# Performance work log

Measured on AMD Instinct MI355X. Metric: run time of the kernel, lower is better.

## Reference

```python
"""Hybrid streaming-encoder trunk: DEPTH layers, each a single adaLN-conditioned,
pre-RMSNormed mixer sub-layer. Two parallel token-mixer branches (short gated
causal convolution, differential attention with QK-norm + rotary under a
block-causal chunk mask) read the same normalised input. Each branch has a
Mamba-style SiLU gate path and is projected to D_MODEL. The branches are merged
by per-channel sigmoid gates computed from the input, followed by one output
projection and an adaLN-gated residual add.

Inputs:  x (BATCH, SEQ, D_MODEL) float32, c (BATCH, D_MODEL) float32,
         per-layer parameters stacked on a leading DEPTH axis.
Output:  (BATCH, SEQ, D_MODEL)
"""
import math
import jax, jax.numpy as jnp
from jax import lax

D_MODEL = 2048
BATCH = 1
SEQ = 8192
DEPTH = 4

CHUNK = 64
Q_BLOCK = 128
D_CONV = 1024
CONV_WIDTH = 3
N_HEADS = 8
HEAD_DIM = 64
V_DIM = 2 * HEAD_DIM
D_ATTN = N_HEADS * V_DIM
ROPE_THETA = 10000.0
EPS = 1e-6
LAMBDA_STD = 0.1
D_IN = 4 * D_CONV + 4 * D_ATTN + 2 * D_MODEL


def rms_norm(x, g):
    xf = x.astype(jnp.float32)
    y = xf * lax.rsqrt(jnp.mean(xf * xf, axis=-1, keepdims=True) + EPS)
    return (y * g.astype(jnp.float32)).astype(x.dtype)


def split_columns(p, sizes):
    outs, start = [], 0
    for s in sizes:
        outs.append(p[..., start:start + s])
        start += s
    return outs


def rope(x, pos):
    half = HEAD_DIM // 2
    inv = ROPE_THETA ** (-jnp.arange(half, dtype=jnp.float32) / half)
    ang = pos.astype(jnp.float32)[:, None] * inv[None, :]
    cos = jnp.cos(ang)[None, :, None, None, :]
    sin = jnp.sin(ang)[None, :, None, None, :]
    xf = x.astype(jnp.float32)
    x1, x2 = xf[..., :half], xf[..., half:]
    out = jnp.concatenate([x1 * cos - x2 * sin, x2 * cos + x1 * sin], axis=-1)
    return out.astype(x.dtype)


def short_conv_branch(u, b_gate, c_gate, z, conv_w, w_out):
    v = c_gate * u
    y = lax.conv_general_dilated(
        v, conv_w[:, None, :], window_strides=(1,),
        padding=((CONV_WIDTH - 1, 0),),
        dimension_numbers=("NWC", "WIO", "NWC"),
        feature_group_count=D_CONV)
    return (b_gate * y * jax.nn.silu(z)) @ w_out


def diff_attention(q, k, v, lam, lambda_init, subln_g):
    bsz, seq = q.shape[0], q.shape[1]
    scale = HEAD_DIM ** -0.5
    k_chunk = jnp.arange(seq) // CHUNK

    def block(i):
        start = i * Q_BLOCK
        qb = lax.dynamic_slice_in_dim(q, start, Q_BLOCK, axis=1)
        s = jnp.einsum("bqhcd,bkhcd->bhcqk", qb, k,
                       preferred_element_type=jnp.float32) * scale
        q_chunk = (start + jnp.arange(Q_BLOCK)) // CHUNK
        mask = k_chunk[None, :] <= q_chunk[:, None]
        s = jnp.where(mask, s, -jnp.inf)
        p = jax.nn.softmax(s, axis=-1)
        a = p[:, :, 0] - lam * p[:, :, 1]
        return jnp.einsum("bhqk,bkhe->bqhe", a.astype(v.dtype), v)

    out = lax.map(block, jnp.arange(seq // Q_BLOCK))
    out = jnp.moveaxis(out, 0, 1).reshape(bsz, seq, N_HEADS, V_DIM)
    out = rms_norm(out, subln_g) * (1.0 - lambda_init)
    return out.reshape(bsz, seq, D_ATTN)


def setup_inputs(seed: int = 0) -> dict:
    key = jax.random.key(seed)
    ks = jax.random.split(key, 18)
    f32 = jnp.float32
    n = lambda k, shape, s: jax.random.normal(k, shape, f32) * s
    return {
        "x": n(ks[0], (BATCH, SEQ, D_MODEL), 1.0),
        "c": n(ks[1], (BATCH, D_MODEL), 1.0),
        "ada_w": n(ks[2], (DEPTH, D_MODEL, 3 * D_MODEL), D_MODEL ** -0.5),
        "ada_b": n(ks[3], (DEPTH, 3 * D_MODEL), 0.01),
        "norm_g": 1.0 + n(ks[4], (DEPTH, D_MODEL), 0.01),
        "w_in": n(ks[5], (DEPTH, D_MODEL, D_IN), D_MODEL ** -0.5),
        "conv_w": n(ks[6], (DEPTH, CONV_WIDTH, D_CONV), CONV_WIDTH ** -0.5),
        "w_conv_out": n(ks[7], (DEPTH, D_CONV, D_MODEL), D_CONV ** -0.5),
        "q_norm_g": 1.0 + n(ks[8], (DEPTH, HEAD_DIM), 0.01),
        "k_norm_g": 1.0 + n(ks[9], (DEPTH, HEAD_DIM), 0.01),
        "lam_q1": n(ks[10], (DEPTH, HEAD_DIM), LAMBDA_STD),
        "lam_k1": n(ks[11], (DEPTH, HEAD_DIM), LAMBDA_STD),
        "lam_q2": n(ks[12], (DEPTH, HEAD_DIM), LAMBDA_STD),
        "lam_k2": n(ks[13], (DEPTH, HEAD_DIM), LAMBDA_STD),
        "subln_g": 1.0 + n(ks[14], (DEPTH, V_DIM), 0.01),
        "w_attn_out": n(ks[15], (DEPTH, D_ATTN, D_MODEL), D_ATTN ** -0.5),
        "w_o": n(ks[16], (DEPTH, D_MODEL, D_MODEL), D_MODEL ** -0.5),
    }


def reference(x, c, ada_w, ada_b, norm_g, w_in, conv_w, w_conv_out, q_norm_g, k_norm_g,
              lam_q1, lam_k1, lam_q2, lam_k2, subln_g, w_attn_out, w_o):
    bsz, seq = x.shape[0], x.shape[1]
    pos = jnp.arange(seq)
    c_act = jax.nn.silu(c)
    sizes = [D_CONV] * 4 + [D_ATTN] * 4 + [D_MODEL] * 2
    for l in range(DEPTH):
        mod = c_act @ ada_w[l] + ada_b[l]
        shift, scale, gate = jnp.split(mod, 3, axis=-1)
        h = rms_norm(x, norm_g[l]) * (1.0 + scale[:, None, :]) + shift[:, None, :]

        proj = h @ w_in[l]
        u, bg, cg, za, q, k, v, zb, ga, gb = split_columns(proj, sizes)

        y_conv = short_conv_branch(u, bg, cg, za, conv_w[l], w_conv_out[l])

        q = rope(rms_norm(q.reshape(bsz, seq, N_HEADS, 2, HEAD_DIM), q_norm_g[l]), pos)
        k = rope(rms_norm(k.reshape(bsz, seq, N_HEADS, 2, HEAD_DIM), k_norm_g[l]), pos)
        v = v.reshape(bsz, seq, N_HEADS, V_DIM)
        lambda_init = 0.8 - 0.6 * math.exp(-0.3 * l)
        lam = (jnp.exp(jnp.sum(lam_q1[l].astype(jnp.float32) * lam_k1[l].astype(jnp.float32)))
               - jnp.exp(jnp.sum(lam_q2[l].astype(jnp.float32) * lam_k2[l].astype(jnp.float32)))
               + lambda_init)
        o_attn = diff_attention(q, k, v, lam, lambda_init, subln_g[l])
        y_attn = (o_attn * jax.nn.silu(zb)) @ w_attn_out[l]

        merged = jax.nn.sigmoid(ga) * y_conv + jax.nn.sigmoid(gb) * y_attn
        x = x + gate[:, None, :] * (merged @ w_o[l])
    return x
```

## Files before the change

kernel.hip:

```cpp
#include <hip/hip_runtime.h>
#include <hip/hip_cooperative_groups.h>
#include <cstdio>
#include <cstdint>
namespace cg = cooperative_groups;
#ifndef REP_PRO
#define REP_PRO 1
#endif
#ifndef REP_NORM
#define REP_NORM 1
#endif
#ifndef REP_INPROJ
#define REP_INPROJ 1
#endif
#ifndef REP_ATT
#define REP_ATT 1
#endif
#ifndef REP_MERGE
#define REP_MERGE 1
#endif
#ifndef MK_MULTI
#define MK_MULTI 0
#endif
namespace pg8 {
#define PG8_LAS __attribute__((address_space(3)))
// ... 78 lines not shown
                    *(u32x4*)(out + (size_t)row * 1024 + colbase + 32) = pack8(oh0 * sc, oh1 * sc); }
        } else if (pn < 32) {
            const bool zb = pn >= 28; const int jt = (pn - 24) & 3; bf16_t* out = zb ? ZB : V; const int col = jt * 256 + wc * 32 + 8 * fq;
#pragma unroll
            for (int ai = 0; ai < 2; ++ai)
#pragma unroll
                for (int m = 0; m < 4; ++m) { const int row = row0 + ai * HALF + m * 16;
#pragma unroll
                    for (int bj = 0; bj < 2; ++bj) { f32x4 a0 = acc[ai][bj][m][0], a1 = acc[ai][bj][m][1];
                        if (zb) {
#pragma unroll
                            for (int j = 0; j < 4; ++j) { a0[j] = silu_f(a0[j]); a1[j] = silu_f(a1[j]); } }
                        *(u32x4*)(out + (size_t)row * 1024 + col + bj * HALF) = pack8(a0, a1); } }
        } else {
            const int jt = pn - 32; const int col = jt * 128 + wc * 32 + 8 * fq;
#pragma unroll
            for (int ai = 0; ai < 2; ++ai)
#pragma unroll
                for (int m = 0; m < 4; ++m) { const int row = row0 + ai * HALF + m * 16;
                    f32x4 r0, r1, s0, s1;
#pragma unroll
                    for (int n = 0; n < 2; ++n)
#pragma unroll
                        for (int j = 0; j < 4; ++j) { const float a = acc[ai][0][m][n][j], b = acc[ai][1][m][n][j];
                            const float ea = fexp2(-a * L2E), eb = fexp2(-b * L2E); const float sb = frcp(1.0f + eb), r = frcp(1.0f + ea);
                            if (n == 0) { r0[j] = r; s0[j] = sb; } else { r1[j] = r; s1[j] = sb; } }
                    *(u32x4*)(R + (size_t)row * 2048 + col) = pack8(r0, r1);
                    *(u32x4*)(SB + (size_t)row * 2048 + col) = pack8(s0, s1); }
        }
    }
};
struct Merge1Epi {
    static constexpr bool PERM = true, AFTER_DRAIN = false;
    const bf16_t* SA; float* T;
    __device__ __forceinline__ void operator()(const f32x4 (&acc)[2][2][4][2], const Unit& u, int wr, int wc, int fr, int fq) const {
        const int row0 = u.pm * BM + wr * 64 + fr, col0 = u.pn * BM + wc * 32 + 8 * fq;
#pragma unroll
        for (int ai = 0; ai < 2; ++ai)
#pragma unroll
            for (int m = 0; m < 4; ++m) {
#pragma unroll
                for (int bj = 0; bj < 2; ++bj) { const size_t off = (size_t)(row0 + ai * HALF + m * 16) * 2048 + col0 + bj * HALF; const u32x4 w = *(const u32x4*)(SA + off);
                    *(f32x4*)(T + off) = acc[ai][bj][m][0] * (f32x4){bf_lo(w.x), bf_hi(w.x), bf_lo(w.y), bf_hi(w.y)}; *(f32x4*)(T + off + 4) = acc[ai][bj][m][1] * (f32x4){bf_lo(w.z), bf_hi(w.z), bf_lo(w.w), bf_hi(w.w)}; }
                if (m & 1) asm volatile("" ::: "memory"); }
    }
};
struct Merge2Epi {
    static constexpr bool PERM = true, AFTER_DRAIN = false;
    const bf16_t* SB; const float* T; bf16_t* O;
    __device__ __forceinline__ void operator()(const f32x4 (&acc)[2][2][4][2], const Unit& u, int wr, int wc, int fr, int fq) const {
        const int row0 = u.pm * BM + wr * 64 + fr, col0 = u.pn * BM + wc * 32 + 8 * fq;
#pragma unroll
        for (int ai = 0; ai < 2; ++ai)
#pragma unroll
            for (int m = 0; m < 4; ++m) {
#pragma unroll
                for (int bj = 0; bj < 2; ++bj) { const size_t off = (size_t)(row0 + ai * HALF + m * 16) * 2048 + col0 + bj * HALF; const u32x4 w = *(const u32x4*)(SB + off);
                    const f32x4 t0 = *(const f32x4*)(T + off), t1 = *(const f32x4*)(T + off + 4);
                    const f32x4 a0 = t0 + acc[ai][bj][m][0] * (f32x4){bf_lo(w.x), bf_hi(w.x), bf_lo(w.y), bf_hi(w.y)}, a1 = t1 + acc[ai][bj][m][1] * (f32x4){bf_lo(w.z), bf_hi(w.z), bf_lo(w.w), bf_hi(w.w)};
                    *(u32x4*)(O + off) = pack8(a0, a1); }
                if (m & 1) asm volatile("" ::: "memory"); }
    }
};
struct ResEpi {
    static constexpr bool PERM = false, AFTER_DRAIN = false;
    const float* xin; float* xout; const float* gate;
    __device__ __forceinline__ void operator()(const f32x4 (&acc)[2][2][4][2], const Unit& u, int wr, int wc, int fr, int fq) const {
        const int row0 = u.pm * BM + wr * 64 + fr, col0 = u.pn * BM + wc * 32 + 4 * fq;
        f32x4 gv[2][2];
#pragma unroll
        for (int bj = 0; bj < 2; ++bj)
#pragma unroll
            for (int n = 0; n < 2; ++n) gv[bj][n] = *(const f32x4*)(gate + col0 + bj * HALF + n * 16);
#pragma unroll
        for (int ai = 0; ai < 2; ++ai)
#pragma unroll
            for (int m = 0; m < 4; ++m) { const size_t off = (size_t)(row0 + ai * HALF + m * 16) * 2048 + col0;
#pragma unroll
                for (int bj = 0; bj < 2; ++bj)
#pragma unroll
                    for (int n = 0; n < 2; ++n) { const f32x4 xi = *(const f32x4*)(xin + off + bj * HALF + n * 16);
                        *(f32x4*)(xout + off + bj * HALF + n * 16) = xi + gv[bj][n] * acc[ai][bj][m][n]; } }
    }
};
template <class Epi, class Sched, bool ALIGN_EPI = false, bool SP2 = false>
__device__ __forceinline__ void gemm_phase(PG8_LAS unsigned char* lds, const Gemm g, const Sched& S, const Epi& E) {
    int tid_ = threadIdx.x; asm volatile("" : "+v"(tid_));
    const int tid = tid_, wid = __builtin_amdgcn_readfirstlane(tid >> 6), lane = tid & 63, wr = wid >> 2, wc = wid & 3, fr = lane & 15, fq = lane >> 4;
    const int K = g.K, nt = K / BK;
    unsigned voffA[2], voffB[2];
#pragma unroll
// ... 110 lines not shown
#undef PG8_SCHED
}
}
constexpr int S_ = 8192, D_ = 2048, DIN = 12288, DEPTH = 4;
constexpr size_t MiB = 1u << 20;
constexpr size_t WS_CTL = 3 * MiB, CTL_BYTES = 65536;
constexpr size_t WS_MOD = 0, WS_ROPE = 1 * MiB, WS_WIN = 4 * MiB, WS_WOUT = 196 * MiB, WS_WO = 228 * MiB, WS_H = 260 * MiB, WS_Q = 292 * MiB, WS_K = 308 * MiB, WS_V = 324 * MiB,
                 WS_VG = 340 * MiB, WS_GG = 356 * MiB, WS_ZB = 372 * MiB, WS_R = 388 * MiB, WS_SB = 420 * MiB, WS_YCAT = 452 * MiB, WS_MG = 484 * MiB, WS_X = 516 * MiB, WS_T = 580 * MiB, WS_END = 644 * MiB;
constexpr int LDS_BYTES = 147456;
#define LAS __attribute__((address_space(3)))
typedef unsigned short bf16;
typedef unsigned v4u __attribute__((ext_vector_type(4)));
typedef unsigned v2u __attribute__((ext_vector_type(2)));
typedef float f32x4 __attribute__((ext_vector_type(4)));
typedef float f32x16 __attribute__((ext_vector_type(16)));
typedef short bf16x8 __attribute__((ext_vector_type(8)));
typedef short s16x4 __attribute__((ext_vector_type(4)));
using pg8::cvt_pk_bf16; using pg8::bf_lo; using pg8::bf_hi; using pg8::fexp2; using pg8::frcp; using pg8::L2E;

struct Args { const float* in[17]; float* out; unsigned char* ws; int ph_lo, ph_hi; };

__device__ __forceinline__ float wave_sum(float v) {
#pragma unroll
    for (int o = 1; o < 64; o <<= 1) v += __shfl_xor(v, o);
    return v;
}
__device__ __forceinline__ int map_in(int n0) {
    if (n0 < 4096) { const int seg = n0 >> 10, ch = n0 & 1023; const int tile = ((seg & 1) ? 8 : 0) + (ch >> 7); return tile * 256 + ((seg >> 1) ? 128 : 0) + (ch & 127); }
    if (n0 < 6144) { const int isk = n0 >= 5120, e = n0 - (isk ? 5120 : 4096), g = e >> 6, d = e & 63; return (16 + 4 * isk + (g >> 2)) * 256 + 128 * (d >> 5) + 32 * (g & 3) + (d & 31); }
    if (n0 < 8192) return n0;
    { const int isb = n0 >= 10240, j = n0 - (isb ? 10240 : 8192); return (32 + (j >> 7)) * 256 + 128 * isb + (j & 127); }
}
__device__ __forceinline__ void transpose_item(const float* W, int N, bf16* WT, int ldd, int koff, int k0, int n0, int drow0, LAS float* scr, int lane) {
#pragma unroll 8
    for (int i = 0; i < 32; ++i) { const int kk = 2 * i + (lane >> 5); scr[kk * 33 + (lane & 31)] = W[(size_t)(k0 + kk) * N + n0 + (lane & 31)]; }
    asm volatile("s_waitcnt lgkmcnt(0)" ::: "memory");
    const int c = lane & 7;
#pragma unroll
    for (int j = 0; j < 4; ++j) { const int n = (lane >> 3) + 8 * j; const LAS float* s = scr + (8 * c) * 33 + n;
        v4u o; o.x = cvt_pk_bf16(s[0 * 33], s[1 * 33]); o.y = cvt_pk_bf16(s[2 * 33], s[3 * 33]); o.z = cvt_pk_bf16(s[4 * 33], s[5 * 33]); o.w = cvt_pk_bf16(s[6 * 33], s[7 * 33]);
        *(v4u*)(WT + (size_t)(drow0 + n) * ldd + koff + k0 + 8 * c) = o; }
    asm volatile("s_waitcnt lgkmcnt(0)" ::: "memory");
}
__device__ __forceinline__ void prologue(const Args& a, LAS unsigned char* lds, int tid, int lane, int wave) {
    unsigned char* ws = a.ws;
    if (blockIdx.x < 192 || gridDim.x < 192) {
        LAS float* cact = (LAS float*)lds; LAS float* red = (LAS float*)(lds + 8192);
        for (int i = tid; i < D_; i += 512) { const float v = a.in[1][i]; cact[i] = pg8::silu_f(v); }
        __syncthreads();
        for (int cgi = blockIdx.x; cgi < 192; cgi += gridDim.x) {
            const int l = cgi / 48, col0 = (cgi % 48) * 128 + 2 * lane;
            const float* w = a.in[2] + (size_t)l * D_ * 6144 + col0; float s0 = 0.f, s1 = 0.f;
#pragma unroll 8
            for (int k = wave * 256; k < wave * 256 + 256; ++k) { const float2 v = *(const float2*)(w + (size_t)k * 6144); const float cv = cact[k]; s0 += cv * v.x; s1 += cv * v.y; }
            red[wave * 128 + 2 * lane] = s0; red[wave * 128 + 2 * lane + 1] = s1;
            __syncthreads();
            if (tid < 128) { float s = a.in[3][l * 6144 + (cgi % 48) * 128 + tid];
#pragma unroll
                for (int w8 = 0; w8 < 8; ++w8) s += red[w8 * 128 + tid];
                ((float*)(ws + WS_MOD))[l * 6144 + (cgi % 48) * 128 + tid] = s; }
            __syncthreads();
        }
    }
    for (int e = blockIdx.x * 512 + tid; e < S_ * 32; e += gridDim.x * 512) {
        const int pos = e >> 5, i = e & 31; const float inv = exp2f(-(float)i * (13.287712379549449f / 32.0f)); const float ang = (float)pos * inv;
        const double rev = (double)ang * 0.15915494309189535; const float fr = (float)(rev - floor(rev));
        ((float2*)(ws + WS_ROPE))[e] = make_float2(__builtin_amdgcn_cosf(fr), __builtin_amdgcn_sinf(fr));
    }
    LAS float* scr = (LAS float*)(lds + wave * 16384);
    const int gw = blockIdx.x * 8 + wave, NGW = gridDim.x * 8;
    constexpr int I_IN = 32 * 384, I_C = 16 * 64, I_A = 16 * 64, I_O = 32 * 64, I_L = I_IN + I_C + I_A + I_O;
    for (int it = gw; it < DEPTH * I_L; it += NGW) {
        const int l = it / I_L; int r = it % I_L;
        if (r < I_IN) { const int kb = r / 384, nb = r % 384; transpose_item(a.in[5] + (size_t)l * D_ * DIN, DIN, (bf16*)(ws + WS_WIN) + (size_t)l * DIN * D_, D_, 0, 64 * kb, 32 * nb, map_in(32 * nb), scr, lane); continue; } r -= I_IN;
        if (r < I_C) { const int kb = r / 64, nb = r % 64; transpose_item(a.in[7] + (size_t)l * 1024 * D_, D_, (bf16*)(ws + WS_WOUT) + (size_t)l * D_ * D_, 1024, 0, 64 * kb, 32 * nb, 32 * nb, scr, lane); continue; } r -= I_C;
        if (r < I_A) { const int kb = r / 64, nb = r % 64; transpose_item(a.in[15] + (size_t)l * 1024 * D_, D_, (bf16*)(ws + WS_WOUT) + (size_t)l * D_ * D_ + (size_t)D_ * 1024, 1024, 0, 64 * kb, 32 * nb, 32 * nb, scr, lane); continue; } r -= I_A;
        { const int kb = r / 64, nb = r % 64; transpose_item(a.in[16] + (size_t)l * D_ * D_, D_, (bf16*)(ws + WS_WO) + (size_t)l * D_ * D_, D_, 0, 64 * kb, 32 * nb, 32 * nb, scr, lane); }
    }
}
__device__ __forceinline__ void norm_phase(const float* x, const float* g, const float* mod, bf16* H, int lane, int wave) {
    const int gw = blockIdx.x * 8 + wave, NGW = gridDim.x * 8;
    for (int row = gw; row < S_; row += NGW) {
        const f32x4* xr = (const f32x4*)(x + (size_t)row * D_) + lane; f32x4 v[8]; float s = 0.f;
#pragma unroll
        for (int j = 0; j < 8; ++j) { v[j] = xr[64 * j]; s += (v[j].x * v[j].x + v[j].y * v[j].y) + (v[j].z * v[j].z + v[j].w * v[j].w); }
        const float rinv = __builtin_amdgcn_rsqf(wave_sum(s) * (1.0f / D_) + 1e-6f);
        v2u* o8 = (v2u*)(H + (size_t)row * D_) + lane;
#pragma unroll
        for (int j = 0; j < 8; ++j) { const int col = 4 * lane + 256 * j; const f32x4 gg = *(const f32x4*)(g + col), sh = *(const f32x4*)(mod + col), sc = *(const f32x4*)(mod + 2048 + col);
            const f32x4 y = v[j] * rinv * gg * (sc + 1.0f) + sh; v2u w; w.x = cvt_pk_bf16(y.x, y.y); w.y = cvt_pk_bf16(y.z, y.w); o8[64 * j] = w; }
    }
}
__device__ __forceinline__ void conv_phase(const bf16* VG, const bf16* GG, const float* cw, bf16* YCAT, int tid) {
    for (int item = blockIdx.x * 512 + tid; item < 1024 * 128; item += gridDim.x * 512) {
        const int cgp = item & 127, rg = item >> 7, ch = cgp * 8, t0 = rg * 8;
        float w0[8], w1[8], w2[8], v0[8], v1[8];
#pragma unroll
        for (int j = 0; j < 8; ++j) { w0[j] = cw[ch + j]; w1[j] = cw[1024 + ch + j]; w2[j] = cw[2048 + ch + j]; v0[j] = 0.f; v1[j] = 0.f; }
        if (t0 > 0) { const v4u a = *(const v4u*)(VG + (size_t)(t0 - 2) * 1024 + ch), b = *(const v4u*)(VG + (size_t)(t0 - 1) * 1024 + ch);
            v0[0] = bf_lo(a.x); v0[1] = bf_hi(a.x); v0[2] = bf_lo(a.y); v0[3] = bf_hi(a.y); v0[4] = bf_lo(a.z); v0[5] = bf_hi(a.z); v0[6] = bf_lo(a.w); v0[7] = bf_hi(a.w);
            v1[0] = bf_lo(b.x); v1[1] = bf_hi(b.x); v1[2] = bf_lo(b.y); v1[3] = bf_hi(b.y); v1[4] = bf_lo(b.z); v1[5] = bf_hi(b.z); v1[6] = bf_lo(b.w); v1[7] = bf_hi(b.w); }
#pragma unroll
        for (int i = 0; i < 8; ++i) { const v4u a = *(const v4u*)(VG + (size_t)(t0 + i) * 1024 + ch), gq = *(const v4u*)(GG + (size_t)(t0 + i) * 1024 + ch);
            float v2[8], gv[8], y[8];
            v2[0] = bf_lo(a.x); v2[1] = bf_hi(a.x); v2[2] = bf_lo(a.y); v2[3] = bf_hi(a.y); v2[4] = bf_lo(a.z); v2[5] = bf_hi(a.z); v2[6] = bf_lo(a.w); v2[7] = bf_hi(a.w);
            gv[0] = bf_lo(gq.x); gv[1] = bf_hi(gq.x); gv[2] = bf_lo(gq.y); gv[3] = bf_hi(gq.y); gv[4] = bf_lo(gq.z); gv[5] = bf_hi(gq.z); gv[6] = bf_lo(gq.w); gv[7] = bf_hi(gq.w);
#pragma unroll
            for (int j = 0; j < 8; ++j) { y[j] = gv[j] * (w0[j] * v0[j] + w1[j] * v1[j] + w2[j] * v2[j]); v0[j] = v1[j]; v1[j] = v2[j]; }
            v4u o; o.x = cvt_pk_bf16(y[0], y[1]); o.y = cvt_pk_bf16(y[2], y[3]); o.z = cvt_pk_bf16(y[4], y[5]); o.w = cvt_pk_bf16(y[6], y[7]);
            *(v4u*)(YCAT + (size_t)(t0 + i) * 1024 + ch) = o; }
    }
}
namespace att {
constexpr int KS = 144, VS = 320, KT_BYTES = 2 * 64 * KS, VT_BYTES = 64 * VS, BUF = KT_BYTES + VT_BYTES;
constexpr float THR = 8.0f;
__device__ __forceinline__ int crow(int r, int hi) { return (r & 3) + 8 * (r >> 2) + 4 * hi; }
__device__ __forceinline__ s16x4 vtr(const LAS unsigned char* p) { return __builtin_bit_cast(s16x4, __builtin_amdgcn_ds_read_tr16_b64_v4i16((LAS s16x4*)p)); }
__device__ __forceinline__ void unit(LAS unsigned char* lds, const bf16* Q, const bf16* K, const bf16* V, const bf16* ZB, bf16* YCAT, const float* subg, float lam, float oscale, int h, int qb, int tid, int lane, int w) {
    const int c = w >> 2, wq = w & 3, r32 = lane & 31, hi = lane >> 5;
    const int q0 = 128 * qb + 32 * wq, NT = 2 * qb + 2, ntw = (q0 >> 6) + 1;
    bf16x8 qf[4];
    { const bf16* qp = Q + (size_t)(q0 + r32) * 1024 + 128 * h + 64 * c + 8 * hi;
#pragma unroll
      for (int ks = 0; ks < 4; ++ks) qf[ks] = *(const bf16x8*)(qp + 16 * ks); }
    const int key_s = tid >> 4, ch_s = tid & 15;
    const bf16* kg = K + (size_t)key_s * 1024 + 128 * h + ch_s * 8; const bf16* vg = V + (size_t)key_s * 1024 + 128 * h + ch_s * 8;
    const int kdst = (ch_s >> 3) * 64 * KS + key_s * KS + (ch_s & 7) * 16, vdst = KT_BYTES + key_s * VS + ch_s * 16;
    v4u kr[2], vr[2];
#define ATT_LOAD(t) do { _Pragma("unroll") for (int i_ = 0; i_ < 2; ++i_) { kr[i_] = *(const v4u*)(kg + (size_t)(64 * (t) + 32 * i_) * 1024); vr[i_] = *(const v4u*)(vg + (size_t)(64 * (t) + 32 * i_) * 1024); } } while (0)
#define ATT_STORE(b) do { _Pragma("unroll") for (int i_ = 0; i_ < 2; ++i_) { *(LAS v4u*)(lds + (b) * BUF + kdst + 32 * i_ * KS) = kr[i_]; *(LAS v4u*)(lds + (b) * BUF + vdst + 32 * i_ * VS) = vr[i_]; } } while (0)
    ATT_LOAD(0); ATT_STORE(0);
    f32x16 o[4];
#pragma unroll
    for (int b = 0; b < 4; ++b) o[b] = f32x16{};
    float mref = -1e30f, l = 0.f;
    const int kfo = c * 64 * KS + r32 * KS + hi * 16;
    const int vfo = KT_BYTES + (4 * hi + ((lane & 15) >> 2)) * VS + (16 * ((lane >> 4) & 1) + 4 * (lane & 3)) * 2;
    for (int t = 0; t < NT; ++t) {
        __syncthreads();
        if (t + 1 < NT) ATT_LOAD(t + 1);
        if (t < ntw) {
            const LAS unsigned char* kb = lds + (t & 1) * BUF + kfo; const LAS unsigned char* vb = lds + (t & 1) * BUF + vfo;
            f32x16 p0 = f32x16{}, p1 = f32x16{};
#pragma unroll
            for (int ks = 0; ks < 4; ++ks) { const bf16x8 a0 = *(const LAS bf16x8*)(kb + ks * 32), a1 = *(const LAS bf16x8*)(kb + 32 * KS + ks * 32);
                p0 = __builtin_amdgcn_mfma_f32_32x32x16_bf16(a0, qf[ks], p0, 0, 0, 0); p1 = __builtin_amdgcn_mfma_f32_32x32x16_bf16(a1, qf[ks], p1, 0, 0, 0); }
            float rm = fmaxf(p0[0], p1[0]);
#pragma unroll
            for (int r = 1; r < 16; ++r) rm = fmaxf(rm, fmaxf(p0[r], p1[r]));
            rm = fmaxf(rm, __shfl_xor(rm, 32));
            if (__any(rm > mref + THR)) { const float mn = fmaxf(mref, rm); const float al = fexp2(mref - mn); mref = mn; l *= al;
#pragma unroll
                for (int b = 0; b < 4; ++b) o[b] *= al; }
            float ls = 0.f;
#pragma unroll
            for (int r = 0; r < 16; ++r) { p0[r] = fexp2(p0[r] - mref); p1[r] = fexp2(p1[r] - mref); ls += p0[r] + p1[r]; }
            l += ls;
            bf16x8 pw[4];
#pragma unroll
            for (int s = 0; s < 4; ++s) { v4u u_;
                if (s < 2) { u_.x = cvt_pk_bf16(p0[8 * s], p0[8 * s + 1]); u_.y = cvt_pk_bf16(p0[8 * s + 2], p0[8 * s + 3]); u_.z = cvt_pk_bf16(p0[8 * s + 4], p0[8 * s + 5]); u_.w = cvt_pk_bf16(p0[8 * s + 6], p0[8 * s + 7]); }
                else { const int s2 = s - 2; u_.x = cvt_pk_bf16(p1[8 * s2], p1[8 * s2 + 1]); u_.y = cvt_pk_bf16(p1[8 * s2 + 2], p1[8 * s2 + 3]); u_.z = cvt_pk_bf16(p1[8 * s2 + 4], p1[8 * s2 + 5]); u_.w = cvt_pk_bf16(p1[8 * s2 + 6], p1[8 * s2 + 7]); }
                pw[s] = __builtin_bit_cast(bf16x8, u_); }
#pragma unroll
            for (int s = 0; s < 4; ++s)
#pragma unroll
                for (int b = 0; b < 4; ++b) { const s16x4 lo = vtr(vb + s * 16 * VS + b * 64), hh = vtr(vb + s * 16 * VS + 8 * VS + b * 64);
                    const bf16x8 vf = (bf16x8){lo[0], lo[1], lo[2], lo[3], hh[0], hh[1], hh[2], hh[3]};
                    o[b] = __builtin_amdgcn_mfma_f32_32x32x16_bf16(vf, pw[s], o[b], 0, 0, 0); }
        }
        if (t + 1 < NT) ATT_STORE((t + 1) & 1);
    }
#undef ATT_LOAD
#undef ATT_STORE
    __syncthreads();
    l += __shfl_xor(l, 32); const float inv = 1.0f / l;
    LAS float* ex = (LAS float*)lds + wq * 4096;
    if (c == 1) {
#pragma unroll
        for (int b = 0; b < 4; ++b)
#pragma unroll
            for (int r = 0; r < 16; ++r) ex[(32 * b + crow(r, hi)) * 32 + r32] = o[b][r] * inv;
    }
    __syncthreads();
    if (c == 0) {
        float ss = 0.f;
#pragma unroll
        for (int b = 0; b < 4; ++b)
#pragma unroll
            for (int r = 0; r < 16; ++r) { const float v = o[b][r] * inv - lam * ex[(32 * b + crow(r, hi)) * 32 + r32]; o[b][r] = v; ss += v * v; }
        ss += __shfl_xor(ss, 32);
        const float rn = __builtin_amdgcn_rsqf(ss * (1.0f / 128.0f) + 1e-6f) * oscale;
        const int row = q0 + r32;
#pragma unroll
        for (int b = 0; b < 4; ++b)
#pragma unroll
            for (int g = 0; g < 4; ++g) { const int dv = 32 * b + 8 * g + 4 * hi;
                const v2u z = *(const v2u*)(ZB + (size_t)row * 1024 + 128 * h + dv); const f32x4 sg = *(const f32x4*)(subg + dv);
                v2u wv; wv.x = cvt_pk_bf16(o[b][4 * g] * rn * sg.x * bf_lo(z.x), o[b][4 * g + 1] * rn * sg.y * bf_hi(z.x)); wv.y = cvt_pk_bf16(o[b][4 * g + 2] * rn * sg.z * bf_lo(z.y), o[b][4 * g + 3] * rn * sg.w * bf_hi(z.y));
                *(v2u*)(YCAT + (size_t)S_ * 1024 + (size_t)row * 1024 + 128 * h + dv) = wv; }
    }
    __syncthreads();
}
}

#define XB_TMO      128
#define XB_XCNT(j)  (256  + 64 * (j))
#define XB_XSUB(j)  (1280 + 64 * (j))
#define XB_XGEN(j)  (2304 + 64 * (j))
// ... 84 lines not shown
    bf16* ZB = (bf16*)(ws + WS_ZB); bf16* Rb = (bf16*)(ws + WS_R); bf16* SBb = (bf16*)(ws + WS_SB); bf16* YC = (bf16*)(ws + WS_YCAT); bf16* MG = (bf16*)(ws + WS_MG); float* XW = (float*)(ws + WS_X);
    for (int l = 0; l < DEPTH; ++l) {
        const int pb = 1 + 5 * l;
        const float* mod = (const float*)(ws + WS_MOD) + l * 6144;
        const float* xin = (l == 0) ? args.in[0] : XW; float* xout = (l == DEPTH - 1) ? args.out : XW;
#ifndef NO_NORM
        RELAUNDER();
        if (IN(pb)) for (int rep_ = 0; rep_ < REP_NORM; ++rep_) norm_phase(xin, args.in[4] + l * D_, mod, Hb, lane, wave);
#endif
        SEAM(pb);
        if (IN(pb + 1)) {
            pg8::Gemm g{Hb, (const bf16*)(ws + WS_WIN) + (size_t)l * DIN * D_, S_, DIN, D_}; pg8::StaticOrder S; S.init(S_, DIN, gridDim.x, (int)blockIdx.x);
            pg8::InProjEpi E{Qb, Kb, Vb, VG, GG, ZB, Rb, SBb, args.in[8] + l * 64, args.in[9] + l * 64, (const float*)(ws + WS_ROPE), 0.125f * L2E};
#ifndef NO_INPROJ
            for (int rep_ = 0; rep_ < REP_INPROJ; ++rep_) pg8::gemm_phase<pg8::InProjEpi, pg8::StaticOrder, true, true>(lds, g, S, E);
#endif
        }
        SEAM(pb + 1);
        if (IN(pb + 2)) { RELAUNDER();
#ifndef NO_CONV
            conv_phase(VG, GG, args.in[6] + l * 3 * 1024, YC, tid);
#endif
            const float s1 = wave_sum(args.in[10][l * 64 + lane] * args.in[11][l * 64 + lane]), s2 = wave_sum(args.in[12][l * 64 + lane] * args.in[13][l * 64 + lane]);
            const float linit = 0.8f - 0.6f * expf(-0.3f * (float)l); const float lam = expf(s1) - expf(s2) + linit;
#ifndef NO_ATT
            for (int rep_ = 0; rep_ < REP_ATT; ++rep_)
            for (int pr = blockIdx.x; pr < 256; pr += gridDim.x) { const int h = pr & 7, pi = pr >> 3;
                att::unit(lds, Qb, Kb, Vb, ZB, YC, args.in[14] + l * 128, lam, 1.0f - linit, h, 63 - pi, tid, lane, wave);
                att::unit(lds, Qb, Kb, Vb, ZB, YC, args.in[14] + l * 128, lam, 1.0f - linit, h, pi, tid, lane, wave); }
#endif
        }
        SEAM(pb + 2);
        if (IN(pb + 3)) {
            pg8::StaticOrder S; S.init(S_, D_, gridDim.x, (int)blockIdx.x); float* Tb = (float*)(ws + WS_T);
#ifndef NO_MERGE
            for (int rep_ = 0; rep_ < REP_MERGE; ++rep_) {
            { pg8::Gemm g{YC, (const bf16*)(ws + WS_WOUT) + (size_t)l * D_ * D_, S_, D_, 1024}; pg8::Merge1Epi E{Rb, Tb};
              pg8::gemm_phase<pg8::Merge1Epi, pg8::StaticOrder, true, true>(lds, g, S, E); }
            { pg8::Gemm g{YC + (size_t)S_ * 1024, (const bf16*)(ws + WS_WOUT) + (size_t)l * D_ * D_ + (size_t)D_ * 1024, S_, D_, 1024}; pg8::Merge2Epi E{SBb, Tb, MG};
              pg8::gemm_phase<pg8::Merge2Epi, pg8::StaticOrder, true, true>(lds, g, S, E); }
            }
#endif
        }
        SEAM(pb + 3);
        if (IN(pb + 4)) {
            pg8::Gemm g{MG, (const bf16*)(ws + WS_WO) + (size_t)l * D_ * D_, S_, D_, D_}; pg8::StaticOrder S; S.init(S_, D_, gridDim.x, (int)blockIdx.x);
            pg8::ResEpi E{xin, xout, mod + 4096};
#ifndef NO_RES
            pg8::gemm_phase<pg8::ResEpi, pg8::StaticOrder, true, true>(lds, g, S, E);
#endif
        }
        SEAM(pb + 4);
    }
#undef IN
#undef SEAM
}
constexpr int N_PHASES = 1 + 5 * DEPTH;

extern "C" void kernel_launch(void* const* d_in, const int* in_sizes, int n_in, void* d_out, int out_size, void* d_ws, size_t ws_size, hipStream_t stream) {
    static int grid = 0;
    if (grid == 0) {
        if (n_in != 17 || out_size != S_ * D_ || ws_size < WS_END) { fprintf(stderr, "kernel_launch: unexpected shapes (n_in %d out %d ws %zu)\n", n_in, out_size, ws_size); grid = -1; return; }
        int dev = 0, cus = 0, per_cu = 0;
        hipGetDevice(&dev); hipDeviceGetAttribute(&cus, hipDeviceAttributeMultiprocessorCount, dev);
        if (hipFuncSetAttribute((const void*)mega_fwd, hipFuncAttributeMaxDynamicSharedMemorySize, LDS_BYTES) != hipSuccess) { fprintf(stderr, "kernel_launch: hipFuncSetAttribute failed\n"); grid = -1; return; }
        if (hipOccupancyMaxActiveBlocksPerMultiprocessor(&per_cu, (const void*)mega_fwd, 512, LDS_BYTES) != hipSuccess || per_cu < 1) { fprintf(stderr, "kernel_launch: occupancy query says %d\n", per_cu); per_cu = 1; }
        (void)hipGetLastError();
// ... 18 lines not shown
```

Before: 3.880 ms.

## Software-pipeline attention QK/PV, bf16 merge temp, vectorize transpose and norm

The attention unit is restructured so the QK^T MFMAs for the next key tile are interleaved with the softmax exp and PV MFMAs of the current tile. K and V now use separate double buffers with K prefetched two tiles ahead, and the first tile initialises the running max. The lazy-rescale threshold is raised, and a zero-reference fast path skips the max subtraction. Separately, the merge temporary between the two output GEMMs is stored as bf16 instead of fp32, the weight transpose uses vectorised nontemporal loads, and the norm phase processes two rows per wave. The bf16 temporary loses precision, and a larger rescale threshold risks fp overflow or precision loss in the exp accumulations.

```diff
diff --git a/kernel.hip b/kernel.hip
--- a/kernel.hip
+++ b/kernel.hip
@@ -134,7 +134,7 @@
 };
 struct Merge1Epi {
     static constexpr bool PERM = true, AFTER_DRAIN = false;
-    const bf16_t* SA; float* T;
+    const bf16_t* SA; bf16_t* T;
     __device__ __forceinline__ void operator()(const f32x4 (&acc)[2][2][4][2], const Unit& u, int wr, int wc, int fr, int fq) const {
         const int row0 = u.pm * BM + wr * 64 + fr, col0 = u.pn * BM + wc * 32 + 8 * fq;
 #pragma unroll
@@ -143,13 +143,13 @@
             for (int m = 0; m < 4; ++m) {
 #pragma unroll
                 for (int bj = 0; bj < 2; ++bj) { const size_t off = (size_t)(row0 + ai * HALF + m * 16) * 2048 + col0 + bj * HALF; const u32x4 w = *(const u32x4*)(SA + off);
-                    *(f32x4*)(T + off) = acc[ai][bj][m][0] * (f32x4){bf_lo(w.x), bf_hi(w.x), bf_lo(w.y), bf_hi(w.y)}; *(f32x4*)(T + off + 4) = acc[ai][bj][m][1] * (f32x4){bf_lo(w.z), bf_hi(w.z), bf_lo(w.w), bf_hi(w.w)}; }
+                    *(u32x4*)(T + off) = pack8(acc[ai][bj][m][0] * (f32x4){bf_lo(w.x), bf_hi(w.x), bf_lo(w.y), bf_hi(w.y)}, acc[ai][bj][m][1] * (f32x4){bf_lo(w.z), bf_hi(w.z), bf_lo(w.w), bf_hi(w.w)}); }
                 if (m & 1) asm volatile("" ::: "memory"); }
     }
 };
 struct Merge2Epi {
     static constexpr bool PERM = true, AFTER_DRAIN = false;
-    const bf16_t* SB; const float* T; bf16_t* O;
+    const bf16_t* SB; const bf16_t* T; bf16_t* O;
     __device__ __forceinline__ void operator()(const f32x4 (&acc)[2][2][4][2], const Unit& u, int wr, int wc, int fr, int fq) const {
         const int row0 = u.pm * BM + wr * 64 + fr, col0 = u.pn * BM + wc * 32 + 8 * fq;
 #pragma unroll
@@ -158,7 +158,7 @@
             for (int m = 0; m < 4; ++m) {
 #pragma unroll
                 for (int bj = 0; bj < 2; ++bj) { const size_t off = (size_t)(row0 + ai * HALF + m * 16) * 2048 + col0 + bj * HALF; const u32x4 w = *(const u32x4*)(SB + off);
-                    const f32x4 t0 = *(const f32x4*)(T + off), t1 = *(const f32x4*)(T + off + 4);
+                    const u32x4 tw = *(const u32x4*)(T + off); const f32x4 t0 = (f32x4){bf_lo(tw.x), bf_hi(tw.x), bf_lo(tw.y), bf_hi(tw.y)}, t1 = (f32x4){bf_lo(tw.z), bf_hi(tw.z), bf_lo(tw.w), bf_hi(tw.w)};
                     const f32x4 a0 = t0 + acc[ai][bj][m][0] * (f32x4){bf_lo(w.x), bf_hi(w.x), bf_lo(w.y), bf_hi(w.y)}, a1 = t1 + acc[ai][bj][m][1] * (f32x4){bf_lo(w.z), bf_hi(w.z), bf_lo(w.w), bf_hi(w.w)};
                     *(u32x4*)(O + off) = pack8(a0, a1); }
                 if (m & 1) asm volatile("" ::: "memory"); }
@@ -335,8 +335,13 @@
     { const int isb = n0 >= 10240, j = n0 - (isb ? 10240 : 8192); return (32 + (j >> 7)) * 256 + 128 * isb + (j & 127); }
 }
 __device__ __forceinline__ void transpose_item(const float* W, int N, bf16* WT, int ldd, int koff, int k0, int n0, int drow0, LAS float* scr, int lane) {
-#pragma unroll 8
-    for (int i = 0; i < 32; ++i) { const int kk = 2 * i + (lane >> 5); scr[kk * 33 + (lane & 31)] = W[(size_t)(k0 + kk) * N + n0 + (lane & 31)]; }
+    {
+        f32x4 v[8]; const float* src = W + (size_t)(k0 + (lane >> 3)) * N + n0 + 4 * (lane & 7);
+#pragma unroll
+        for (int i = 0; i < 8; ++i) v[i] = __builtin_nontemporal_load((const f32x4*)(src + (size_t)(8 * i) * N));
+#pragma unroll
+        for (int i = 0; i < 8; ++i) { LAS float* d = scr + (8 * i + (lane >> 3)) * 33 + 4 * (lane & 7); d[0] = v[i].x; d[1] = v[i].y; d[2] = v[i].z; d[3] = v[i].w; }
+    }
     asm volatile("s_waitcnt lgkmcnt(0)" ::: "memory");
     const int c = lane & 7;
 #pragma unroll
@@ -383,15 +388,21 @@
 }
 __device__ __forceinline__ void norm_phase(const float* x, const float* g, const float* mod, bf16* H, int lane, int wave) {
     const int gw = blockIdx.x * 8 + wave, NGW = gridDim.x * 8;
-    for (int row = gw; row < S_; row += NGW) {
-        const f32x4* xr = (const f32x4*)(x + (size_t)row * D_) + lane; f32x4 v[8]; float s = 0.f;
-#pragma unroll
-        for (int j = 0; j < 8; ++j) { v[j] = xr[64 * j]; s += (v[j].x * v[j].x + v[j].y * v[j].y) + (v[j].z * v[j].z + v[j].w * v[j].w); }
-        const float rinv = __builtin_amdgcn_rsqf(wave_sum(s) * (1.0f / D_) + 1e-6f);
-        v2u* o8 = (v2u*)(H + (size_t)row * D_) + lane;
+    for (int row = gw; row < S_; row += 2 * NGW) {
+        const int row2 = row + NGW; const bool has2 = row2 < S_;
+        const f32x4* xr = (const f32x4*)(x + (size_t)row * D_) + lane; const f32x4* xr2 = (const f32x4*)(x + (size_t)(has2 ? row2 : row) * D_) + lane;
+        f32x4 v[8], u[8]; float s = 0.f, s2 = 0.f;
+#pragma unroll
+        for (int j = 0; j < 8; ++j) { v[j] = xr[64 * j]; u[j] = xr2[64 * j]; }
+#pragma unroll
+        for (int j = 0; j < 8; ++j) { s += (v[j].x * v[j].x + v[j].y * v[j].y) + (v[j].z * v[j].z + v[j].w * v[j].w); s2 += (u[j].x * u[j].x + u[j].y * u[j].y) + (u[j].z * u[j].z + u[j].w * u[j].w); }
+        const float rinv = __builtin_amdgcn_rsqf(wave_sum(s) * (1.0f / D_) + 1e-6f), rinv2 = __builtin_amdgcn_rsqf(wave_sum(s2) * (1.0f / D_) + 1e-6f);
+        v2u* o8 = (v2u*)(H + (size_t)row * D_) + lane; v2u* o82 = (v2u*)(H + (size_t)row2 * D_) + lane;
 #pragma unroll
         for (int j = 0; j < 8; ++j) { const int col = 4 * lane + 256 * j; const f32x4 gg = *(const f32x4*)(g + col), sh = *(const f32x4*)(mod + col), sc = *(const f32x4*)(mod + 2048 + col);
-            const f32x4 y = v[j] * rinv * gg * (sc + 1.0f) + sh; v2u w; w.x = cvt_pk_bf16(y.x, y.y); w.y = cvt_pk_bf16(y.z, y.w); o8[64 * j] = w; }
+            const f32x4 gs = gg * (sc + 1.0f);
+            const f32x4 y = v[j] * rinv * gs + sh; v2u w; w.x = cvt_pk_bf16(y.x, y.y); w.y = cvt_pk_bf16(y.z, y.w); o8[64 * j] = w;
+            if (has2) { const f32x4 y2 = u[j] * rinv2 * gs + sh; v2u w2; w2.x = cvt_pk_bf16(y2.x, y2.y); w2.y = cvt_pk_bf16(y2.z, y2.w); o82[64 * j] = w2; } }
     }
 }
 __device__ __forceinline__ void conv_phase(const bf16* VG, const bf16* GG, const float* cw, bf16* YCAT, int tid) {
@@ -416,68 +427,89 @@
 }
 namespace att {
 constexpr int KS = 144, VS = 320, KT_BYTES = 2 * 64 * KS, VT_BYTES = 64 * VS, BUF = KT_BYTES + VT_BYTES;
-constexpr float THR = 8.0f;
+constexpr float THR = 24.0f;
 __device__ __forceinline__ int crow(int r, int hi) { return (r & 3) + 8 * (r >> 2) + 4 * hi; }
 __device__ __forceinline__ s16x4 vtr(const LAS unsigned char* p) { return __builtin_bit_cast(s16x4, __builtin_amdgcn_ds_read_tr16_b64_v4i16((LAS s16x4*)p)); }
-__device__ __forceinline__ void unit(LAS unsigned char* lds, const bf16* Q, const bf16* K, const bf16* V, const bf16* ZB, bf16* YCAT, const float* subg, float lam, float oscale, int h, int qb, int tid, int lane, int w) {
-    const int c = w >> 2, wq = w & 3, r32 = lane & 31, hi = lane >> 5;
+#define ATT_SB() __builtin_amdgcn_sched_barrier(0)
+__device__ __forceinline__ bf16x8 pack_slab(const f32x16& p, int s2) { v4u u_; u_.x = cvt_pk_bf16(p[8 * s2], p[8 * s2 + 1]); u_.y = cvt_pk_bf16(p[8 * s2 + 2], p[8 * s2 + 3]); u_.z = cvt_pk_bf16(p[8 * s2 + 4], p[8 * s2 + 5]); u_.w = cvt_pk_bf16(p[8 * s2 + 6], p[8 * s2 + 7]); return __builtin_bit_cast(bf16x8, u_); }
+__device__ __forceinline__ void unit(LAS unsigned char* lds, const bf16* Q, const bf16* K, const bf16* V, const bf16* ZB, bf16* YCAT, const float* subg, float lam, float oscale, int h, int qb, int tid_in, int lane_in, int w) {
+    int tid = tid_in; asm volatile("" : "+v"(tid)); int lane = tid & 63;
+    const int c = w >> 2, wq = w & 3; int r32 = lane & 31, hi = lane >> 5;
     const int q0 = 128 * qb + 32 * wq, NT = 2 * qb + 2, ntw = (q0 >> 6) + 1;
     bf16x8 qf[4];
     { const bf16* qp = Q + (size_t)(q0 + r32) * 1024 + 128 * h + 64 * c + 8 * hi;
 #pragma unroll
       for (int ks = 0; ks < 4; ++ks) qf[ks] = *(const bf16x8*)(qp + 16 * ks); }
     const int key_s = tid >> 4, ch_s = tid & 15;
-    const bf16* kg = K + (size_t)key_s * 1024 + 128 * h + ch_s * 8; const bf16* vg = V + (size_t)key_s * 1024 + 128 * h + ch_s * 8;
-    const int kdst = (ch_s >> 3) * 64 * KS + key_s * KS + (ch_s & 7) * 16, vdst = KT_BYTES + key_s * VS + ch_s * 16;
+    const unsigned goff = (unsigned)(key_s * 1024 + ch_s * 8) * 2u;
+    const char* kgb = (const char*)(K + 128 * h); const char* vgb = (const char*)(V + 128 * h);
+    const int kdst = (ch_s >> 3) * 64 * KS + key_s * KS + (ch_s & 7) * 16, vdst = 2 * KT_BYTES + key_s * VS + ch_s * 16;
     v4u kr[2], vr[2];
-#define ATT_LOAD(t) do { _Pragma("unroll") for (int i_ = 0; i_ < 2; ++i_) { kr[i_] = *(const v4u*)(kg + (size_t)(64 * (t) + 32 * i_) * 1024); vr[i_] = *(const v4u*)(vg + (size_t)(64 * (t) + 32 * i_) * 1024); } } while (0)
-#define ATT_STORE(b) do { _Pragma("unroll") for (int i_ = 0; i_ < 2; ++i_) { *(LAS v4u*)(lds + (b) * BUF + kdst + 32 * i_ * KS) = kr[i_]; *(LAS v4u*)(lds + (b) * BUF + vdst + 32 * i_ * VS) = vr[i_]; } } while (0)
-    ATT_LOAD(0); ATT_STORE(0);
+#define ATT_LOADK(t) do { _Pragma("unroll") for (int i_ = 0; i_ < 2; ++i_) kr[i_] = *(const v4u*)(kgb + (size_t)(64 * (t) + 32 * i_) * 2048 + goff); } while (0)
+#define ATT_LOADV(t) do { _Pragma("unroll") for (int i_ = 0; i_ < 2; ++i_) vr[i_] = *(const v4u*)(vgb + (size_t)(64 * (t) + 32 * i_) * 2048 + goff); } while (0)
+#define ATT_STOREK(b) do { _Pragma("unroll") for (int i_ = 0; i_ < 2; ++i_) *(LAS v4u*)(lds + (b) * KT_BYTES + kdst + 32 * i_ * KS) = kr[i_]; } while (0)
+#define ATT_STOREV(b) do { _Pragma("unroll") for (int i_ = 0; i_ < 2; ++i_) *(LAS v4u*)(lds + (b) * VT_BYTES + vdst + 32 * i_ * VS) = vr[i_]; } while (0)
+    const int kfo = c * 64 * KS + r32 * KS + hi * 16;
+    const int vfo = 2 * KT_BYTES + (4 * hi + ((lane & 15) >> 2)) * VS + (16 * ((lane >> 4) & 1) + 4 * (lane & 3)) * 2;
+    ATT_LOADK(0); ATT_LOADV(0); ATT_STOREK(0); ATT_STOREV(0); ATT_LOADK(1); ATT_STOREK(1);
     f32x16 o[4];
 #pragma unroll
     for (int b = 0; b < 4; ++b) o[b] = f32x16{};
-    float mref = -1e30f, l = 0.f;
-    const int kfo = c * 64 * KS + r32 * KS + hi * 16;
-    const int vfo = KT_BYTES + (4 * hi + ((lane & 15) >> 2)) * VS + (16 * ((lane >> 4) & 1) + 4 * (lane & 3)) * 2;
-    for (int t = 0; t < NT; ++t) {
-        __syncthreads();
-        if (t + 1 < NT) ATT_LOAD(t + 1);
-        if (t < ntw) {
-            const LAS unsigned char* kb = lds + (t & 1) * BUF + kfo; const LAS unsigned char* vb = lds + (t & 1) * BUF + vfo;
-            f32x16 p0 = f32x16{}, p1 = f32x16{};
-#pragma unroll
-            for (int ks = 0; ks < 4; ++ks) { const bf16x8 a0 = *(const LAS bf16x8*)(kb + ks * 32), a1 = *(const LAS bf16x8*)(kb + 32 * KS + ks * 32);
-                p0 = __builtin_amdgcn_mfma_f32_32x32x16_bf16(a0, qf[ks], p0, 0, 0, 0); p1 = __builtin_amdgcn_mfma_f32_32x32x16_bf16(a1, qf[ks], p1, 0, 0, 0); }
-            float rm = fmaxf(p0[0], p1[0]);
-#pragma unroll
-            for (int r = 1; r < 16; ++r) rm = fmaxf(rm, fmaxf(p0[r], p1[r]));
-            rm = fmaxf(rm, __shfl_xor(rm, 32));
-            if (__any(rm > mref + THR)) { const float mn = fmaxf(mref, rm); const float al = fexp2(mref - mn); mref = mn; l *= al;
-#pragma unroll
-                for (int b = 0; b < 4; ++b) o[b] *= al; }
-            float ls = 0.f;
-#pragma unroll
-            for (int r = 0; r < 16; ++r) { p0[r] = fexp2(p0[r] - mref); p1[r] = fexp2(p1[r] - mref); ls += p0[r] + p1[r]; }
-            l += ls;
-            bf16x8 pw[4];
-#pragma unroll
-            for (int s = 0; s < 4; ++s) { v4u u_;
-                if (s < 2) { u_.x = cvt_pk_bf16(p0[8 * s], p0[8 * s + 1]); u_.y = cvt_pk_bf16(p0[8 * s + 2], p0[8 * s + 3]); u_.z = cvt_pk_bf16(p0[8 * s + 4], p0[8 * s + 5]); u_.w = cvt_pk_bf16(p0[8 * s + 6], p0[8 * s + 7]); }
-                else { const int s2 = s - 2; u_.x = cvt_pk_bf16(p1[8 * s2], p1[8 * s2 + 1]); u_.y = cvt_pk_bf16(p1[8 * s2 + 2], p1[8 * s2 + 3]); u_.z = cvt_pk_bf16(p1[8 * s2 + 4], p1[8 * s2 + 5]); u_.w = cvt_pk_bf16(p1[8 * s2 + 6], p1[8 * s2 + 7]); }
-                pw[s] = __builtin_bit_cast(bf16x8, u_); }
-#pragma unroll
-            for (int s = 0; s < 4; ++s)
-#pragma unroll
-                for (int b = 0; b < 4; ++b) { const s16x4 lo = vtr(vb + s * 16 * VS + b * 64), hh = vtr(vb + s * 16 * VS + 8 * VS + b * 64);
-                    const bf16x8 vf = (bf16x8){lo[0], lo[1], lo[2], lo[3], hh[0], hh[1], hh[2], hh[3]};
-                    o[b] = __builtin_amdgcn_mfma_f32_32x32x16_bf16(vf, pw[s], o[b], 0, 0, 0); }
-        }
-        if (t + 1 < NT) ATT_STORE((t + 1) & 1);
-    }
-#undef ATT_LOAD
-#undef ATT_STORE
+    float mref = 0.f, l = 0.f; bool zero = true;
+    f32x16 sa = f32x16{}, sb = f32x16{}, sc = f32x16{}, sd = f32x16{};
+    __syncthreads();
+    { const LAS unsigned char* kb = lds + kfo;
+#pragma unroll
+      for (int ks = 0; ks < 4; ++ks) { const bf16x8 a0 = *(const LAS bf16x8*)(kb + ks * 32), a1 = *(const LAS bf16x8*)(kb + 32 * KS + ks * 32);
+          sa = __builtin_amdgcn_mfma_f32_32x32x16_bf16(a0, qf[ks], sa, 0, 0, 0); sb = __builtin_amdgcn_mfma_f32_32x32x16_bf16(a1, qf[ks], sb, 0, 0, 0); }
+      float rm = fmaxf(sa[0], sb[0]);
+#pragma unroll
+      for (int r_ = 1; r_ < 16; ++r_) rm = fmaxf(rm, fmaxf(sa[r_], sb[r_]));
+      rm = fmaxf(rm, __shfl_xor(rm, 32));
+      if (__any(fabsf(rm) > THR)) { mref = rm; zero = false; } }
+#define ATT_EXP8(P, s2) do { if (zero) { _Pragma("unroll") for (int r_ = 0; r_ < 8; ++r_) { P[8 * (s2) + r_] = fexp2(P[8 * (s2) + r_]); ls += P[8 * (s2) + r_]; } } \
+        else { _Pragma("unroll") for (int r_ = 0; r_ < 8; ++r_) { P[8 * (s2) + r_] = fexp2(P[8 * (s2) + r_] - mref); ls += P[8 * (s2) + r_]; } } } while (0)
+#define ATT_VRD(dst, s_) do { _Pragma("unroll") for (int b_ = 0; b_ < 4; ++b_) { const s16x4 lo_ = vtr(vb + (s_) * 16 * VS + b_ * 64), hh_ = vtr(vb + (s_) * 16 * VS + 8 * VS + b_ * 64); \
+        dst[b_] = (bf16x8){lo_[0], lo_[1], lo_[2], lo_[3], hh_[0], hh_[1], hh_[2], hh_[3]}; } } while (0)
+#define ATT_PV(vf, pw_) do { _Pragma("unroll") for (int b_ = 0; b_ < 4; ++b_) o[b_] = __builtin_amdgcn_mfma_f32_32x32x16_bf16(vf[b_], pw_, o[b_], 0, 0, 0); } while (0)
+#define ATT_STEP(C0, C1, N0, N1, t) do { \
+        __syncthreads(); \
+        if ((t) + 2 < NT) ATT_LOADK((t) + 2); \
+        if ((t) + 1 < NT) ATT_LOADV((t) + 1); \
+        const LAS unsigned char* kb = lds + (((t) + 1) & 1) * KT_BYTES + kfo; const LAS unsigned char* vb = lds + ((t) & 1) * VT_BYTES + vfo; \
+        { float rm = fmaxf(C0[0], C1[0]); \
+          _Pragma("unroll") for (int r_ = 1; r_ < 16; ++r_) rm = fmaxf(rm, fmaxf(C0[r_], C1[r_])); \
+          rm = fmaxf(rm, __shfl_xor(rm, 32)); \
+          if (__any(rm > mref + THR)) { const float mn = fmaxf(mref, rm); const float al = fexp2(mref - mn); mref = mn; l *= al; zero = false; \
+              _Pragma("unroll") for (int b_ = 0; b_ < 4; ++b_) o[b_] *= al; } } \
+        bf16x8 kf[4], vfa[4]; float ls = 0.f; bf16x8 pwa; \
+        _Pragma("unroll") for (int ks = 0; ks < 2; ++ks) { kf[2 * ks] = *(const LAS bf16x8*)(kb + ks * 32); kf[2 * ks + 1] = *(const LAS bf16x8*)(kb + 32 * KS + ks * 32); } \
+        ATT_VRD(vfa, 0); ATT_SB(); ATT_EXP8(C0, 0); pwa = pack_slab(C0, 0); ATT_SB(); \
+        N0 = __builtin_amdgcn_mfma_f32_32x32x16_bf16(kf[0], qf[0], f32x16{}, 0, 0, 0); N1 = __builtin_amdgcn_mfma_f32_32x32x16_bf16(kf[1], qf[0], f32x16{}, 0, 0, 0); \
+        N0 = __builtin_amdgcn_mfma_f32_32x32x16_bf16(kf[2], qf[1], N0, 0, 0, 0); N1 = __builtin_amdgcn_mfma_f32_32x32x16_bf16(kf[3], qf[1], N1, 0, 0, 0); \
+        _Pragma("unroll") for (int ks = 0; ks < 2; ++ks) { kf[2 * ks] = *(const LAS bf16x8*)(kb + (ks + 2) * 32); kf[2 * ks + 1] = *(const LAS bf16x8*)(kb + 32 * KS + (ks + 2) * 32); } \
+        ATT_PV(vfa, pwa); ATT_VRD(vfa, 1); ATT_EXP8(C0, 1); pwa = pack_slab(C0, 1); ATT_SB(); \
+        N0 = __builtin_amdgcn_mfma_f32_32x32x16_bf16(kf[0], qf[2], N0, 0, 0, 0); N1 = __builtin_amdgcn_mfma_f32_32x32x16_bf16(kf[1], qf[2], N1, 0, 0, 0); \
+        N0 = __builtin_amdgcn_mfma_f32_32x32x16_bf16(kf[2], qf[3], N0, 0, 0, 0); N1 = __builtin_amdgcn_mfma_f32_32x32x16_bf16(kf[3], qf[3], N1, 0, 0, 0); \
+        ATT_PV(vfa, pwa); ATT_VRD(vfa, 2); ATT_EXP8(C1, 0); pwa = pack_slab(C1, 0); ATT_SB(); \
+        ATT_PV(vfa, pwa); ATT_VRD(vfa, 3); ATT_EXP8(C1, 1); pwa = pack_slab(C1, 1); ATT_SB(); \
+        ATT_PV(vfa, pwa); l += ls; \
+        if ((t) + 1 >= ntw) { asm volatile("" ::: "memory"); _Pragma("unroll") for (int r_ = 0; r_ < 16; ++r_) { N0[r_] = -1e30f; N1[r_] = -1e30f; } } \
+        if ((t) + 2 < NT) ATT_STOREK((t) & 1); \
+        if ((t) + 1 < NT) ATT_STOREV(((t) + 1) & 1); \
+    } while (0)
+    for (int t = 0; t < NT; t += 2) { ATT_STEP(sa, sb, sc, sd, t); ATT_STEP(sc, sd, sa, sb, t + 1); }
+#undef ATT_LOADK
+#undef ATT_LOADV
+#undef ATT_STOREK
+#undef ATT_STOREV
+#undef ATT_EXP8
+#undef ATT_VRD
+#undef ATT_PV
+#undef ATT_STEP
     __syncthreads();
     l += __shfl_xor(l, 32); const float inv = 1.0f / l;
+    { int t2 = tid_in; asm volatile("" : "+v"(t2)); lane = t2 & 63; r32 = lane & 31; hi = lane >> 5; }
     LAS float* ex = (LAS float*)lds + wq * 4096;
     if (c == 1) {
 #pragma unroll
@@ -628,7 +660,7 @@
         }
         SEAM(pb + 2);
         if (IN(pb + 3)) {
-            pg8::StaticOrder S; S.init(S_, D_, gridDim.x, (int)blockIdx.x); float* Tb = (float*)(ws + WS_T);
+            pg8::StaticOrder S; S.init(S_, D_, gridDim.x, (int)blockIdx.x); bf16* Tb = (bf16*)(ws + WS_T);
 #ifndef NO_MERGE
             for (int rep_ = 0; rep_ < REP_MERGE; ++rep_) {
             { pg8::Gemm g{YC, (const bf16*)(ws + WS_WOUT) + (size_t)l * D_ * D_, S_, D_, 1024}; pg8::Merge1Epi E{Rb, Tb};
```

After: 3.678 ms. 5.2% less time.
